# Performance work log

Measured on AMD Instinct MI355X. Metric: run time of the kernel, lower is better.

The kernel has to match this reference:

```python
"""Hybrid bidirectional encoder block: parallel head groups (2-D neighbourhood attention + windowed GQA with sinks) and a conv-gated MLP, all adaLN-modulated.

Inputs:
  x        (BATCH, SEQ, D_MODEL) float32 residual stream
  c        (BATCH, D_MODEL) float32 per-sequence conditioning vector
  per-layer parameters stacked on a leading DEPTH axis
Output:
  (BATCH, SEQ, D_MODEL) float32
"""
import jax, jax.numpy as jnp
from jax import lax

D_MODEL = 1024
BATCH = 16
SEQ = 2048
DEPTH = 1

HEAD_DIM = 64
NA_HEADS = 8
NA_WIDTH = NA_HEADS * HEAD_DIM
GRID_W = 64
NA_ROWS_MAX = 8
NA_COLS = 16
SW_HEADS = 8
SW_KV_HEADS = 2
SW_GROUP = SW_HEADS // SW_KV_HEADS
SW_WIDTH = SW_HEADS * HEAD_DIM
SW_KV_WIDTH = SW_KV_HEADS * HEAD_DIM
SW_WINDOW = 128
SW_BLOCK = 128
MIX_WIDTH = NA_WIDTH + SW_WIDTH
IN_WIDTH = 3 * NA_WIDTH + SW_WIDTH + 2 * SW_KV_WIDTH
D_FF = 2816
CONV_W = 3
ROPE_THETA = 10000.0
EPS = 1e-6
NEG = -1e30


def rmsnorm(x, g):
    xf = x.astype(jnp.float32)
    y = xf * lax.rsqrt(jnp.mean(xf * xf, axis=-1, keepdims=True) + EPS)
    return (y * g.astype(jnp.float32)).astype(x.dtype)


def rope(t, pos):
    half = HEAD_DIM // 2
    inv = ROPE_THETA ** (-jnp.arange(half, dtype=jnp.float32) / half)
    ang = pos.astype(jnp.float32)[:, None] * inv[None, :]
    cos = jnp.cos(ang)[None, :, None, :].astype(t.dtype)
    sin = jnp.sin(ang)[None, :, None, :].astype(t.dtype)
    t1, t2 = t[..., :half], t[..., half:]
    return jnp.concatenate([t1 * cos - t2 * sin, t2 * cos + t1 * sin], axis=-1)


def neighbourhood_attention(q, k, v, rpb):
    B, S = q.shape[0], q.shape[1]
    rows = S // GRID_W
    wr = min(NA_ROWS_MAX, rows)

    def grid(t):
        return t.reshape(B, rows, GRID_W, NA_HEADS, HEAD_DIM).transpose(0, 3, 1, 2, 4)

    r = jnp.arange(rows)
    rs = jnp.clip(r - wr // 2, 0, rows - wr)
    row_idx = rs[:, None] + jnp.arange(wr)[None, :]
    kb = jnp.take(grid(k), row_idx, axis=2).reshape(B, NA_HEADS, rows, wr * GRID_W, HEAD_DIM)
    vb = jnp.take(grid(v), row_idx, axis=2).reshape(B, NA_HEADS, rows, wr * GRID_W, HEAD_DIM)

    col = jnp.arange(GRID_W)
    cs = jnp.clip(col - NA_COLS // 2, 0, GRID_W - NA_COLS)
    col_ok = (col[None, :] >= cs[:, None]) & (col[None, :] < cs[:, None] + NA_COLS)
    dc = jnp.clip(col[None, :] - col[:, None] + NA_COLS - 1, 0, 2 * NA_COLS - 2)
    dr = row_idx - r[:, None] + NA_ROWS_MAX - 1
    bias = rpb[:, dr[:, None, :, None], dc[None, :, None, :]]
    bias = jnp.where(col_ok[None, None, :, None, :], bias.astype(jnp.float32), NEG)
    bias = bias.reshape(NA_HEADS, rows, GRID_W, wr * GRID_W)

    s = jnp.einsum('bhrqd,bhrkd->bhrqk', grid(q), kb,
                   preferred_element_type=jnp.float32) * (HEAD_DIM ** -0.5) + bias[None]
    p = jax.nn.softmax(s, axis=-1).astype(v.dtype)
    o = jnp.einsum('bhrqk,bhrkd->bhrqd', p, vb)
    return o.transpose(0, 2, 3, 1, 4).reshape(B, S, NA_WIDTH)


def window_sink_attention(q, k, v, sink):
    B, S = q.shape[0], q.shape[1]
    nb = S // SW_BLOCK
    qb = q.reshape(B, nb, SW_BLOCK, SW_KV_HEADS, SW_GROUP, HEAD_DIM)

    def band(t):
        tp = jnp.pad(t, ((0, 0), (SW_BLOCK, SW_BLOCK), (0, 0), (0, 0)))
        tp = tp.reshape(B, nb + 2, SW_BLOCK, SW_KV_HEADS, HEAD_DIM)
        return jnp.concatenate([tp[:, :-2], tp[:, 1:-1], tp[:, 2:]], axis=2)

    kw, vw = band(k), band(v)
    blk = jnp.arange(nb)[:, None] * SW_BLOCK
    qpos = blk + jnp.arange(SW_BLOCK)[None, :]
    kpos = blk - SW_BLOCK + jnp.arange(3 * SW_BLOCK)[None, :]
    ok = (jnp.abs(qpos[:, :, None] - kpos[:, None, :]) <= SW_WINDOW) \
        & ((kpos >= 0) & (kpos < S))[:, None, :]

    s = jnp.einsum('bnqhgd,bnkhd->bhgnqk', qb, kw,
                   preferred_element_type=jnp.float32) * (HEAD_DIM ** -0.5)
    s = jnp.where(ok[None, None, None], s, NEG)
    sk = sink.astype(jnp.float32).reshape(1, SW_KV_HEADS, SW_GROUP, 1, 1)
    m = jnp.maximum(jnp.max(s, axis=-1), sk)
    p = jnp.exp(s - m[..., None])
    den = jnp.sum(p, axis=-1) + jnp.exp(sk - m)
    p = (p / den[..., None]).astype(v.dtype)
    o = jnp.einsum('bhgnqk,bnkhd->bnqhgd', p, vw)
    return o.reshape(B, S, SW_WIDTH)


def setup_inputs(seed: int = 0) -> dict:
    key = jax.random.key(seed)
    ks = jax.random.split(key, 20)
    L, D = DEPTH, D_MODEL

    def nrm(k, shape, scale):
        return jax.random.normal(k, shape, jnp.float32) * scale

    return {
        "x": nrm(ks[0], (BATCH, SEQ, D), 1.0),
        "c": nrm(ks[1], (BATCH, D), 1.0),
        "w_ada": nrm(ks[2], (L, D, 6 * D), 0.5 * D ** -0.5),
        "b_ada": nrm(ks[3], (L, 6 * D), 0.02),
        "g_attn": 1.0 + nrm(ks[4], (L, D), 0.02),
        "w_in": nrm(ks[5], (L, D, IN_WIDTH), D ** -0.5),
        "na_rpb": nrm(ks[6], (L, NA_HEADS, 2 * NA_ROWS_MAX - 1, 2 * NA_COLS - 1), 0.1),
        "sw_sink": nrm(ks[7], (L, SW_HEADS), 0.5),
        "g_na_out": 1.0 + nrm(ks[8], (L, NA_WIDTH), 0.02),
        "g_sw_out": 1.0 + nrm(ks[9], (L, SW_WIDTH), 0.02),
        "w_out": nrm(ks[10], (L, MIX_WIDTH, D), MIX_WIDTH ** -0.5),
        "g_ffn": 1.0 + nrm(ks[11], (L, D), 0.02),
        "w_up": nrm(ks[12], (L, D, 2 * D_FF), D ** -0.5),
        "conv_w": nrm(ks[13], (L, CONV_W, D_FF), CONV_W ** -0.5),
        "conv_b": nrm(ks[14], (L, D_FF), 0.02),
        "w_down": nrm(ks[15], (L, D_FF, D), D_FF ** -0.5),
        "g_final": 1.0 + nrm(ks[16], (D,), 0.02),
    }


def reference(x, c, w_ada, b_ada, g_attn, w_in, na_rpb, sw_sink, g_na_out, g_sw_out,
              w_out, g_ffn, w_up, conv_w, conv_b, w_down, g_final):
    S = x.shape[1]
    pos = jnp.arange(S)
    splits = [NA_WIDTH, 2 * NA_WIDTH, 3 * NA_WIDTH, 3 * NA_WIDTH + SW_WIDTH,
              3 * NA_WIDTH + SW_WIDTH + SW_KV_WIDTH]
    for l in range(DEPTH):
        mod = jax.nn.silu(c) @ w_ada[l] + b_ada[l]
        shift_a, scale_a, gate_a, shift_f, scale_f, gate_f = [
            m[:, None, :] for m in jnp.split(mod, 6, axis=-1)]

        h = rmsnorm(x, g_attn[l]) * (1.0 + scale_a) + shift_a
        proj = h @ w_in[l]
        qa, ka, va, qb, kb, vb = jnp.split(proj, splits, axis=-1)
        Bn = x.shape[0]
        qa = qa.reshape(Bn, S, NA_HEADS, HEAD_DIM)
        ka = ka.reshape(Bn, S, NA_HEADS, HEAD_DIM)
        va = va.reshape(Bn, S, NA_HEADS, HEAD_DIM)
        qb = rope(qb.reshape(Bn, S, SW_HEADS, HEAD_DIM), pos)
        kb = rope(kb.reshape(Bn, S, SW_KV_HEADS, HEAD_DIM), pos)
        vb = vb.reshape(Bn, S, SW_KV_HEADS, HEAD_DIM)

        o_a = rmsnorm(neighbourhood_attention(qa, ka, va, na_rpb[l]), g_na_out[l])
        o_b = rmsnorm(window_sink_attention(qb, kb, vb, sw_sink[l]), g_sw_out[l])
        mix = jnp.concatenate([o_a, o_b], axis=-1) @ w_out[l]
        x = x + gate_a * mix

        h = rmsnorm(x, g_ffn[l]) * (1.0 + scale_f) + shift_f
        val, gt = jnp.split(h @ w_up[l], 2, axis=-1)
        gp = jnp.pad(gt, ((0, 0), (1, 1), (0, 0)))
        cw = conv_w[l]
        gc = gp[:, :-2] * cw[0] + gp[:, 1:-1] * cw[1] + gp[:, 2:] * cw[2] + conv_b[l]
        x = x + gate_f * ((jax.nn.silu(gc) * val) @ w_down[l])
    return rmsnorm(x, g_final)
```

## Files before the change

### kernel.hip

```cpp
#include <hip/hip_runtime.h>
#include <hip/hip_cooperative_groups.h>
#include <cstdio>
#include <cstdint>
namespace cg = cooperative_groups;
namespace pg8 {
#define PG8_LAS __attribute__((address_space(3)))
typedef unsigned short bf16_t;
typedef short bf16x8 __attribute__((ext_vector_type(8)));
typedef float f32x4 __attribute__((ext_vector_type(4)));
typedef unsigned u32x4 __attribute__((ext_vector_type(4)));
constexpr int BM = 256, BK = 64, HALF = 128, HTB = HALF * BK * 2  , STAGE_BYTES = 8 * HTB, NXCD = 8, WGM = 8;

__host__ __device__ __forceinline__ int lds_byte(int r, int c) { const int st = (r >> 4) * 2 + (c >> 5), rr = r & 15, cc = c & 31, ob = rr * 64 + cc * 2; return st * 1024 + (ob ^ (((ob >> 9) & 1) << 5)); }
__host__ __device__ __forceinline__ void stage_rc(int b, int& R, int& C) { const int st = b / 1024, sb = b % 1024, swz = sb ^ (((sb >> 9) & 1) << 5); R = (st >> 1) * 16 + swz / 64; C = (st & 1) * 32 + (swz % 64) / 2; }
__host__ __device__ __forceinline__ int perm32(int rho) { const int n = rho >> 4, i = rho & 15; return 8 * (i >> 2) + 4 * n + (i & 3); }

struct Unit { int pm, pn; };
struct Gemm { const bf16_t* A; const bf16_t* Bt; int M, N, K; };

struct StaticOrder {
    int nM, nN, nwg, G, c;
    __host__ __device__ void init(int M, int N, int G_, int c_) { nM = M / BM; nN = N / BM; nwg = nM * nN; G = G_; c = c_; }
    __host__ __device__ bool next(int i, Unit& u) const {
        const long L = (long)i * G + c; if (L >= nwg) return false;
// ... 271 lines not shown
                float* sb = SB + ((size_t)(chunk * 2 + (fr == 15 ? 1 : 0)) * 3) * 2816 + ff0;
#pragma unroll
                for (int n = 0; n < 2; ++n) { *(f32x4*)(sb + 4 * n) = (f32x4){bG[4 * n], bG[4 * n + 1], bG[4 * n + 2], bG[4 * n + 3]}; *(f32x4*)(sb + 2816 + 4 * n) = (f32x4){bV[4 * n], bV[4 * n + 1], bV[4 * n + 2], bV[4 * n + 3]};
                    *(f32x4*)(sb + 5632 + 4 * n) = (f32x4){bC[4 * n], bC[4 * n + 1], bC[4 * n + 2], bC[4 * n + 3]}; }
            }
        }
    }
};
}
using namespace pg8;
#define LAS PG8_LAS
typedef float f32x16 __attribute__((ext_vector_type(16)));
typedef short s16x4 __attribute__((ext_vector_type(4)));
typedef short v4i16_t __attribute__((ext_vector_type(4)));
typedef unsigned u32x2 __attribute__((ext_vector_type(2)));

constexpr int NB = 16, SEQ = 2048, DM = 1024, MTOK = NB * SEQ, NIN = 2304, DFF = 2816, NUP = 5632;
constexpr float EPS = 1e-6f;
constexpr size_t MiB = 1u << 20;
constexpr size_t WS_BAR = 0, BAR_ZERO_BYTES = 16384;
constexpr size_t WS_MOD = 1 * MiB, WS_COS = 2 * MiB, WS_SIN = 2 * MiB + 512 * 1024, WS_WIN = 4 * MiB, WS_WOUT = 10 * MiB, WS_WUP = 12 * MiB, WS_WDN = 24 * MiB;
constexpr size_t WS_H = 32 * MiB, WS_PROJ = 96 * MiB, WS_AO = 240 * MiB, WS_ACT = 96 * MiB  , WS_SB = 304 * MiB, WS_X1B = 346 * MiB, WS_END = 410 * MiB;
static_assert(WS_ACT + (size_t)MTOK * DFF * 2 <= WS_SB && WS_SB + (size_t)512 * 2 * 3 * DFF * 4 <= WS_END, "ws map");
constexpr int LDS_BYTES = 147456, LDS_BARST_OFF = 131072;
constexpr int ATT_BIAS_OFF = 0, ATT_BSTR = 640, ATT_V_OFF = 20480, ATT_VROW = 192, ATT_VBUF = 32 * ATT_VROW, ATT_RED_OFF = ATT_V_OFF + 8 * 2 * ATT_VBUF;
static_assert(ATT_RED_OFF + 2 * 8 * 64 * 4 <= LDS_BYTES, "attention LDS");

__device__ __forceinline__ float wave_sum(float v) {
#pragma unroll
    for (int o = 1; o < 64; o <<= 1) v += __shfl_xor(v, o);
    return v;
}
__device__ __forceinline__ s16x4 vtr(unsigned a) { return __builtin_bit_cast(s16x4, __builtin_amdgcn_ds_read_tr16_b64_v4i16((LAS v4i16_t*)(a))); }
__device__ __forceinline__ f32x16 mfma32(bf16x8 a, bf16x8 b, f32x16 c) { return __builtin_amdgcn_mfma_f32_32x32x16_bf16(a, b, c, 0, 0, 0); }
__device__ __forceinline__ bf16x8 pack8(float a0, float a1, float a2, float a3, float a4, float a5, float a6, float a7) {
    u32x4 w; w.x = cvt_pk_bf16(a0, a1); w.y = cvt_pk_bf16(a2, a3); w.z = cvt_pk_bf16(a4, a5); w.w = cvt_pk_bf16(a6, a7); return __builtin_bit_cast(bf16x8, w);
}
struct NaXf {
    const LAS float* bt; int kc0;
    template <int QUAD> __device__ __forceinline__ void apply(f32x16& s) const {
#pragma unroll
        for (int i = 0; i < 16; ++i) { const int a = i >> 2, b = i & 3, ap = QUAD ? 0 : a, ra = QUAD ? a : 0;
            const float bias = bt[ra * 31 + 8 * ap + b]; const bool ok = (unsigned)(kc0 + 8 * ap + b) < 16u; s[i] = ok ? s[i] + bias : -1e30f; }
    }
};
struct SwXf {
    int mode, ql, h, dq;
    __device__ __forceinline__ void apply(f32x16& s) const {
        {
#pragma unroll
            for (int i = 0; i < 16; ++i) { const int kb = 8 * (i >> 2) + 4 * h + (i & 3); const int d = dq + kb - ql; const bool ok = (d >= -128) && (d <= 128); s[i] = ok ? s[i] : -1e30f; }
        }
    }
};
struct AttnSt { f32x16 o0, o1; float m, l; };
__device__ __forceinline__ void attn_softmax_pv(f32x16& s, AttnSt& st, unsigned vaddr) {
    float mx = s[0];
#pragma unroll
    for (int i = 1; i < 16; ++i) mx = fmaxf(mx, s[i]);
    mx = fmaxf(mx, __shfl_xor(mx, 32));
    const float mn = fmaxf(st.m, mx), al = __builtin_amdgcn_exp2f(st.m - mn); st.m = mn;
    float ps = 0.f;
#pragma unroll
    for (int i = 0; i < 16; ++i) { s[i] = __builtin_amdgcn_exp2f(s[i] - mn); ps += s[i]; }
    st.l = st.l * al + ps; st.o0 = st.o0 * al; st.o1 = st.o1 * al;
    const bf16x8 p0 = pack8(s[0], s[1], s[2], s[3], s[4], s[5], s[6], s[7]), p1 = pack8(s[8], s[9], s[10], s[11], s[12], s[13], s[14], s[15]);
    bf16x8 a[2][2];
#pragma unroll
    for (int db = 0; db < 2; ++db)
#pragma unroll
        for (int ks = 0; ks < 2; ++ks) { const s16x4 lo = vtr(vaddr + ks * 16 * ATT_VROW + db * 64), hi = vtr(vaddr + ks * 16 * ATT_VROW + 8 * ATT_VROW + db * 64);
            a[db][ks] = (bf16x8){lo[0], lo[1], lo[2], lo[3], hi[0], hi[1], hi[2], hi[3]}; }
    st.o0 = mfma32(a[0][0], p0, st.o0); st.o0 = mfma32(a[0][1], p1, st.o0);
    st.o1 = mfma32(a[1][0], p0, st.o1); st.o1 = mfma32(a[1][1], p1, st.o1);
}
struct BlkDesc { int base, hs; };
__device__ __forceinline__ void load_k(bf16x8 (&kf)[4], const bf16_t* proj, int koff, const BlkDesc& d, int ql, int h) {
    const bf16_t* p = proj + (size_t)(d.base + (d.hs ? (ql & 7) + (ql >> 3) * 64 : ql)) * NIN + koff + 32 * h;
#pragma unroll
    for (int kk = 0; kk < 4; ++kk) kf[kk] = *(const bf16x8*)(p + 8 * kk);
}
__device__ __forceinline__ void load_v(u32x4 (&vf)[4], const bf16_t* proj, int voff, const BlkDesc& d, int lane) {
#pragma unroll
    for (int i = 0; i < 4; ++i) { const int x = 8 * i + (lane >> 3); vf[i] = *(const u32x4*)(proj + (size_t)(d.base + (d.hs ? (x & 7) + (x >> 3) * 64 : x)) * NIN + voff + 8 * (lane & 7)); }
}
__device__ __forceinline__ void store_v(LAS unsigned char* vb, const u32x4 (&vf)[4], int lane) {
#pragma unroll
    for (int i = 0; i < 4; ++i) *(LAS u32x4*)(vb + (8 * i + (lane >> 3)) * ATT_VROW + 16 * (lane & 7)) = vf[i];
}

struct UnitId { int valid, swp, b, sub; };
__device__ __forceinline__ UnitId unit_id(int it, int G, int bid) {
    UnitId d; const int u = it * G + bid; d.valid = (u < 1536) ? 1 : 0; const int q3 = u / 3, r3 = u - 3 * q3;
    d.swp = (r3 == 2) ? 1 : 0;
    if (d.swp) { d.b = q3 >> 5; d.sub = q3 & 31; } else { const int idx = q3 * 2 + r3; d.b = idx >> 6; d.sub = idx & 63; }
    return d;
}
struct UnitPre { int valid, tokq, qoff, koff, voff; BlkDesc d0; };
__device__ __forceinline__ UnitPre unit_pre(int it, int G, int bid, int wave, int ql) {
    UnitPre p; const UnitId d = unit_id(it, G, bid); p.valid = d.valid;
    if (!d.swp) { const int r = d.sub >> 1, jp = d.sub & 1, rs = min(max(r - 4, 0), 24);
        p.tokq = d.b * SEQ + r * 64 + 32 * jp + ql; p.qoff = wave * 64; p.koff = 512 + wave * 64; p.voff = 1024 + wave * 64; p.d0.base = d.b * SEQ + rs * 64 + 32 * jp; p.d0.hs = 0; }
    else { const int q0 = 64 * d.sub, kvh = wave >> 2, tlo = max(0, (128 - q0) / 32);
        p.tokq = d.b * SEQ + q0 + ql; p.qoff = 1536 + wave * 64; p.koff = 2048 + kvh * 64; p.voff = 2176 + kvh * 64; p.d0.base = d.b * SEQ + q0 - 128 + 32 * tlo; p.d0.hs = 0; }
    return p;
}
__device__ __forceinline__ f32x16 qk_scores(const bf16x8 (&kf)[4], const bf16x8 (&qf)[4]) {
    f32x16 s;
#pragma unroll
    for (int e = 0; e < 16; ++e) s[e] = 0.f;
#pragma unroll
    for (int kk = 0; kk < 4; ++kk) s = mfma32(kf[kk], qf[kk], s);
    return s;
}
__device__ __forceinline__ float attn_norm_l(AttnSt& st) {
    const float lt = st.l + __shfl_xor(st.l, 32), inv = 1.f / lt;
    float ss = 0.f;
#pragma unroll
    for (int i = 0; i < 16; ++i) { st.o0[i] *= inv; st.o1[i] *= inv; ss += st.o0[i] * st.o0[i] + st.o1[i] * st.o1[i]; }
    return ss + __shfl_xor(ss, 32);
}
__device__ __forceinline__ void attn_store(const AttnSt& st, float rn, bf16_t* op) {
#pragma unroll
    for (int a = 0; a < 4; ++a) {
        u32x2 w0, w1;
        w0.x = cvt_pk_bf16(st.o0[4 * a] * rn, st.o0[4 * a + 1] * rn); w0.y = cvt_pk_bf16(st.o0[4 * a + 2] * rn, st.o0[4 * a + 3] * rn);
        w1.x = cvt_pk_bf16(st.o1[4 * a] * rn, st.o1[4 * a + 1] * rn); w1.y = cvt_pk_bf16(st.o1[4 * a + 2] * rn, st.o1[4 * a + 3] * rn);
        *(u32x2*)(op + 8 * a) = w0; *(u32x2*)(op + 32 + 8 * a) = w1;
    }
}
__device__ __forceinline__ void attn_phase(LAS unsigned char* lds, const bf16_t* __restrict__ proj, bf16_t* __restrict__ ao, const float* __restrict__ rpb, const float* __restrict__ sink) {
    const int tid = threadIdx.x, wave = __builtin_amdgcn_readfirstlane(tid >> 6), lane = tid & 63, ql = lane & 31, h = lane >> 5;
    const int G = gridDim.x, bid = blockIdx.x;
    LAS float* btab = (LAS float*)(lds + ATT_BIAS_OFF);
    LAS unsigned char* vbuf = lds + ATT_V_OFF + wave * 2 * ATT_VBUF;
    LAS float* red = (LAS float*)(lds + ATT_RED_OFF);
    bf16x8 qf[4], kf[4], kn[4]; u32x4 vf[4];
    { const UnitPre p = unit_pre(0, G, bid, wave, ql);
      if (p.valid) {
#pragma unroll
          for (int kk = 0; kk < 4; ++kk) qf[kk] = *(const bf16x8*)(proj + (size_t)p.tokq * NIN + p.qoff + 32 * h + 8 * kk);
          load_k(kf, proj, p.koff, p.d0, ql, h); load_v(vf, proj, p.voff, p.d0, lane); } }
#pragma unroll
    for (int i0 = 0; i0 < 8 * ATT_BSTR; i0 += 512) { const int i = i0 + tid, hh = i / ATT_BSTR, j = i % ATT_BSTR - 64; const bool okb = (j >= 0 && j < 465); const float v = rpb[okb ? hh * 465 + j : 0]; btab[i] = okb ? v * LOG2E : 0.f; }
    __syncthreads();
    const int g4 = lane >> 4, i16 = lane & 15;
    const unsigned trb = (unsigned)((4 * (g4 >> 1) + (i16 >> 2)) * ATT_VROW + (16 * (g4 & 1) + 4 * (i16 & 3)) * 2);
    const unsigned vb0 = (unsigned)(size_t)vbuf;
    for (int it = 0;; ++it) {
        const UnitId ud = unit_id(it, G, bid); if (!ud.valid) break;
        const int b = ud.b, sub = ud.sub;
        AttnSt st, stB;
#pragma unroll
        for (int i = 0; i < 16; ++i) { st.o0[i] = 0.f; st.o1[i] = 0.f; stB.o0[i] = 0.f; stB.o1[i] = 0.f; }
        stB.m = 0.f; stB.l = 1.f;
        int tokq, goff;
        store_v(vbuf, vf, lane);
        if (!ud.swp) {
            const int r = sub >> 1, jp = sub & 1, rs = min(max(r - 4, 0), 24), qcol = 32 * jp + ql, cs = min(max(qcol - 8, 0), 48), cq0 = jp ? 24 : 32;
            tokq = b * SEQ + r * 64 + qcol; goff = 0;
            const int koff = 512 + wave * 64, voff = 1024 + wave * 64;
            st.m = -1e30f; st.l = 0.f;
            const LAS float* bt0 = btab + wave * ATT_BSTR + 64;
            auto desc = [&](int i) { BlkDesc d; if (i < 8) { d.base = b * SEQ + (rs + i) * 64 + 32 * jp; d.hs = 0; } else { d.base = b * SEQ + (rs + 4 * (i - 8)) * 64 + cq0; d.hs = 1; } return d; };
            for (int i = 0; i < 10; ++i) {
                if (i + 1 < 10) { const BlkDesc d = desc(i + 1); load_k(kn, proj, koff, d, ql, h); load_v(vf, proj, voff, d, lane); }
                f32x16 s = qk_scores(kf, qf);
                if (i < 8) { const int R = rs + i, c0 = 32 * jp; NaXf xf{bt0 + (R - r + 7) * 31 + (c0 + 4 * h - qcol + 15), c0 + 4 * h - cs}; xf.apply<0>(s); }
                else { const int R = rs + 4 * (i - 8); NaXf xf{bt0 + (R - r + 7) * 31 + (cq0 + 4 * h - qcol + 15), cq0 + 4 * h - cs}; xf.apply<1>(s); }
                attn_softmax_pv(s, st, vb0 + (unsigned)((i & 1) * ATT_VBUF) + trb);
                if (i + 1 < 10) { store_v(vbuf + ((i + 1) & 1) * ATT_VBUF, vf, lane);
#pragma unroll
                    for (int kk = 0; kk < 4; ++kk) kf[kk] = kn[kk]; }
            }
        } else {
            const int q0 = 64 * sub; tokq = b * SEQ + q0 + ql; goff = 512;
            const int kvh = wave >> 2, koff = 2048 + kvh * 64, voff = 2176 + kvh * 64;
            bf16x8 qB[4];
#pragma unroll
            for (int kk = 0; kk < 4; ++kk) qB[kk] = *(const bf16x8*)(proj + (size_t)(tokq + 32) * NIN + 1536 + wave * 64 + 32 * h + 8 * kk);
            st.m = sink[wave] * LOG2E; st.l = (h == 0) ? 1.f : 0.f; stB.m = st.m; stB.l = st.l;
            const int tlo = max(0, (128 - q0) / 32), thi = min(9, (SEQ - 1 - (q0 - 128)) / 32);
            for (int t = tlo, i = 0; t <= thi; ++t, ++i) {
                if (t + 1 <= thi) { BlkDesc d; d.base = b * SEQ + q0 - 128 + 32 * (t + 1); d.hs = 0; load_k(kn, proj, koff, d, ql, h); load_v(vf, proj, voff, d, lane); }
                const unsigned va = vb0 + (unsigned)((i & 1) * ATT_VBUF) + trb;
                if (t <= 8) { f32x16 s = qk_scores(kf, qf); if (t == 0 || t == 8) { SwXf xf{0, ql, h, 32 * t - 128}; xf.apply(s); } attn_softmax_pv(s, st, va); }
                if (t >= 1) { f32x16 s = qk_scores(kf, qB); if (t == 1 || t == 9) { SwXf xf{0, ql, h, 32 * t - 160}; xf.apply(s); } attn_softmax_pv(s, stB, va); }
                if (t + 1 <= thi) { store_v(vbuf + ((i + 1) & 1) * ATT_VBUF, vf, lane);
#pragma unroll
                    for (int kk = 0; kk < 4; ++kk) kf[kk] = kn[kk]; }
            }
        }
        bf16x8 qn[4];
        const UnitPre pn = unit_pre(it + 1, G, bid, wave, ql);
        if (pn.valid) {
#pragma unroll
            for (int kk = 0; kk < 4; ++kk) qn[kk] = *(const bf16x8*)(proj + (size_t)pn.tokq * NIN + pn.qoff + 32 * h + 8 * kk);
            load_k(kn, proj, pn.koff, pn.d0, ql, h); load_v(vf, proj, pn.voff, pn.d0, lane); }
        const float ssA = attn_norm_l(st), ssB = ud.swp ? attn_norm_l(stB) : 0.f;
        LAS float* rp = red + (it & 1) * 512;
        if (h == 0) { rp[wave * 64 + ql] = ssA; rp[wave * 64 + 32 + ql] = ssB; }
        __syncthreads();
        float totA = 0.f, totB = 0.f;
#pragma unroll
        for (int w = 0; w < 8; ++w) { totA += rp[w * 64 + ql]; totB += rp[w * 64 + 32 + ql]; }
        bf16_t* op = ao + (size_t)tokq * DM + goff + wave * 64 + 4 * h;
        attn_store(st, 1.f / sqrtf(totA * (1.f / 512.f) + EPS), op);
        if (ud.swp) attn_store(stB, 1.f / sqrtf(totB * (1.f / 512.f) + EPS), op + (size_t)32 * DM);
        if (pn.valid) {
#pragma unroll
            for (int kk = 0; kk < 4; ++kk) { qf[kk] = qn[kk]; kf[kk] = kn[kk]; } }
    }
    __syncthreads();
}

#define XB_TMO      128
#define XB_XCNT(j)  (256  + 64 * (j))
#define XB_XSUB(j)  (1280 + 64 * (j))
#define XB_XGEN(j)  (2304 + 64 * (j))
#define XB_TOP      3328
#define XB_TOPGEN   3392
#define XCD_BAR_WORDS 3456
#define XB_SPIN_CAP (1u << 18)

__device__ __forceinline__ unsigned xb_ld(unsigned* p)              { return __hip_atomic_load(p, __ATOMIC_RELAXED, __HIP_MEMORY_SCOPE_AGENT); }
__device__ __forceinline__ unsigned xb_add(unsigned* p, unsigned v) { return __hip_atomic_fetch_add(p, v, __ATOMIC_RELAXED, __HIP_MEMORY_SCOPE_AGENT); }
__device__ __forceinline__ unsigned xb_xcc_id() { return (unsigned)__builtin_amdgcn_s_getreg((3 << 11) | 20) & 0xFu; }
#define XB_SPIN(cond, bar) do { unsigned _sp = 0; while (cond) { __builtin_amdgcn_s_sleep(1); \
    if ((++_sp & 255u) == 0u) { if (xb_ld(&(bar)[XB_TMO])) break; if (_sp > XB_SPIN_CAP) { atomicAdd(&(bar)[XB_TMO], 1u); break; } } } } while (0)

struct XcdBarrier {
    unsigned* bar; unsigned x;
    volatile LAS unsigned* st;
};

__device__ __forceinline__ XcdBarrier xcd_barrier_post(unsigned* bar, volatile LAS unsigned* st) {
    XcdBarrier b; b.bar = bar; b.x = xb_xcc_id(); b.st = st;
    if (threadIdx.x == 0) (void)xb_add(&bar[XB_XCNT(b.x)], 1u);
    return b;
}
__device__ __forceinline__ void xcd_barrier_complete(unsigned* bar, unsigned x, unsigned& nloc, unsigned& nx) {
    const unsigned G = gridDim.x * gridDim.y * gridDim.z;
    unsigned sum, cnt, mine, sp = 0u;
    for (;;) {
        sum = 0u; cnt = 0u; mine = 0u;
#pragma unroll
        for (unsigned j = 0; j < 16; ++j) { const unsigned c = xb_ld(&bar[XB_XCNT(j)]); sum += c; cnt += (c > 0u) ? 1u : 0u; mine = (j == x) ? c : mine; }
        if (sum == G) break;
        __builtin_amdgcn_s_sleep(1);
        if ((++sp & 255u) == 0u) { if (xb_ld(&bar[XB_TMO])) break; if (sp > XB_SPIN_CAP) { atomicAdd(&bar[XB_TMO], 1u); break; } }
    }
    nloc = mine > 0u ? mine : 1u; nx = cnt > 0u ? cnt : 1u;
}

__device__ __forceinline__ void xcd_barrier(const XcdBarrier& b) {
    asm volatile("s_waitcnt vmcnt(0)" ::: "memory");
    __syncthreads();
    if (threadIdx.x == 0) {
        unsigned* bar = b.bar;
        __builtin_amdgcn_s_waitcnt(0);
        unsigned nloc = b.st[0], nx = b.st[1];
        if (nloc == 0u) { xcd_barrier_complete(bar, b.x, nloc, nx); b.st[0] = nloc; b.st[1] = nx; }
        const unsigned old = xb_add(&bar[XB_XSUB(b.x)], 1u);
        const unsigned gen = old / nloc;
        if (old + 1u == (gen + 1u) * nloc) {
            __builtin_amdgcn_fence(__ATOMIC_RELEASE, "agent");
            asm volatile("s_waitcnt vmcnt(0)" ::: "memory");
            const unsigned og = xb_add(&bar[XB_TOP], 1u);
            const unsigned tg = og / nx;
            if (og + 1u == (tg + 1u) * nx) xb_add(&bar[XB_TOPGEN], 1u);
            else XB_SPIN(xb_ld(&bar[XB_TOPGEN]) == tg, bar);
            __builtin_amdgcn_fence(__ATOMIC_ACQUIRE, "agent");
            xb_add(&bar[XB_XGEN(b.x)], 1u);
            asm volatile("s_waitcnt vmcnt(0)" ::: "memory");
        } else {
            XB_SPIN(xb_ld(&bar[XB_XGEN(b.x)]) == gen, bar);
            __builtin_amdgcn_fence(__ATOMIC_ACQUIRE, "agent");
            asm volatile("s_waitcnt vmcnt(0)" ::: "memory");
        }
    }
    __syncthreads();
}


__device__ __forceinline__ unsigned f2bf(float f) { unsigned u = __builtin_bit_cast(unsigned, f); return (u + 0x7fffu + ((u >> 16) & 1u)) >> 16; }
__device__ __forceinline__ unsigned pk2(float lo, float hi) { return f2bf(lo) | (f2bf(hi) << 16); }
template <int MAP> __device__ __forceinline__ int rowmap(int n) {
    if (MAP == 1) { if (n < 1536 || n >= 2176) return n; const int e = n - 1536, hh = e >> 6, d = e & 63, dd = d & 31, Gq = dd >> 2, i = dd & 3; return 1536 + 64 * hh + 8 * Gq + (d >= 32 ? 4 : 0) + i; }
    if (MAP == 2) { const int g = (n >= DFF) ? 1 : 0, ff = n - g * DFF; return 256 * (ff >> 7) + 128 * g + (ff & 127); }
    return n;
}
template <int MAP> __device__ __forceinline__ void transpose_item(const float* __restrict__ W, int K, int N, bf16_t* __restrict__ WT, const float* __restrict__ kscale, LAS float* scr, int item, int lane) {
    const int nblk = N / 32, kb = item / nblk, nb = item % nblk, k0 = 64 * kb, n0 = 32 * nb;
#pragma unroll
    for (int i = 0; i < 32; ++i) { const int kk = 2 * i + (lane >> 5); float v = W[(size_t)(k0 + kk) * N + n0 + (lane & 31)]; if (kscale) v *= kscale[k0 + kk]; scr[kk * 33 + (lane & 31)] = v; }
    asm volatile("s_waitcnt lgkmcnt(0)" ::: "memory");
    const int c = lane & 7;
#pragma unroll
    for (int j = 0; j < 4; ++j) { const int n = (lane >> 3) + 8 * j; const LAS float* s = scr + (8 * c) * 33 + n;
        u32x4 o; o.x = pk2(s[0 * 33], s[1 * 33]); o.y = pk2(s[2 * 33], s[3 * 33]); o.z = pk2(s[4 * 33], s[5 * 33]); o.w = pk2(s[6 * 33], s[7 * 33]);
        *(u32x4*)(WT + (size_t)rowmap<MAP>(n0 + n) * K + k0 + 8 * c) = o; }
    asm volatile("s_waitcnt lgkmcnt(0)" ::: "memory");
}
template <int MODE> __device__ __forceinline__ void row_phase(const float* src, bf16_t* dst, float* io, const float* __restrict__ g, const float* __restrict__ mod, int shift_off, int scale_off) {
    const int lane = threadIdx.x & 63, gw = blockIdx.x * 8 + (threadIdx.x >> 6), NGW = gridDim.x * 8, rpw = MTOK / NGW, m_beg = gw * rpw, m_end = (gw == NGW - 1) ? MTOK : m_beg + rpw;
    const float* base = (MODE == 0) ? src : io;
    for (int m0 = m_beg; m0 < m_end; m0 += 4) {
        f32x4 cur[4][4];
#pragma unroll
        for (int r = 0; r < 4; ++r)
#pragma unroll
            for (int j = 0; j < 4; ++j) cur[r][j] = ((const f32x4*)(base + (size_t)min(m0 + r, MTOK - 1) * DM) + lane)[64 * j];
        const int b = m0 >> 11;
        f32x4 gv[4], sc[4], sh[4];
#pragma unroll
        for (int j = 0; j < 4; ++j) { const int c = 4 * lane + 256 * j; gv[j] = *(const f32x4*)(g + c);
            if (MODE == 0) { sc[j] = *(const f32x4*)(mod + b * 6144 + scale_off + c) + 1.f; sh[j] = *(const f32x4*)(mod + b * 6144 + shift_off + c); } }
        float ss[4];
#pragma unroll
        for (int r = 0; r < 4; ++r) { ss[r] = 0.f;
#pragma unroll
            for (int j = 0; j < 4; ++j) { const f32x4 v = cur[r][j]; ss[r] += (v.x * v.x + v.y * v.y) + (v.z * v.z + v.w * v.w); } }
#pragma unroll
        for (int o = 1; o < 64; o <<= 1) {
#pragma unroll
            for (int r = 0; r < 4; ++r) ss[r] += __shfl_xor(ss[r], o); }
#pragma unroll
        for (int r = 0; r < 4; ++r) {
            const int m = m0 + r; if (m >= m_end) break;
            const float rstd = 1.f / sqrtf(ss[r] * (1.f / DM) + EPS);
            if (MODE == 0) { unsigned long long* o8 = (unsigned long long*)(dst + (size_t)m * DM) + lane;
#pragma unroll
                for (int j = 0; j < 4; ++j) { const f32x4 y = cur[r][j] * rstd * gv[j] * sc[j] + sh[j]; o8[64 * j] = (unsigned long long)(cvt_pk_bf16(y.x, y.y)) | ((unsigned long long)cvt_pk_bf16(y.z, y.w) << 32); } }
            else { f32x4* xr = (f32x4*)(io + (size_t)m * DM) + lane;
#pragma unroll
                for (int j = 0; j < 4; ++j) xr[64 * j] = cur[r][j] * rstd * gv[j]; }
        }
    }
}
template <int MODE> __device__ __forceinline__ void row_phase_b16(const bf16_t* src, bf16_t* dst, float* outf, const float* __restrict__ g, const float* __restrict__ mod, int shift_off, int scale_off) {
    const int lane = threadIdx.x & 63, gw = blockIdx.x * 8 + (threadIdx.x >> 6), NGW = gridDim.x * 8, rpw = MTOK / NGW, m_beg = gw * rpw, m_end = (gw == NGW - 1) ? MTOK : m_beg + rpw;
    for (int m0 = m_beg; m0 < m_end; m0 += 4) {
        u32x4 raw[4][2];
#pragma unroll
        for (int r = 0; r < 4; ++r) { const bf16_t* p = src + (size_t)min(m0 + r, MTOK - 1) * DM + 8 * lane; raw[r][0] = *(const u32x4*)p; raw[r][1] = *(const u32x4*)(p + 512); }
        const int b = m0 >> 11;
        f32x4 gv[4], sc[4], sh[4];
#pragma unroll
        for (int j = 0; j < 4; ++j) { const int c = (j >> 1) * 512 + 8 * lane + 4 * (j & 1); gv[j] = *(const f32x4*)(g + c);
            if (MODE == 0) { sc[j] = *(const f32x4*)(mod + b * 6144 + scale_off + c) + 1.f; sh[j] = *(const f32x4*)(mod + b * 6144 + shift_off + c); } }
        f32x4 cur[4][4]; float ss[4];
#pragma unroll
        for (int r = 0; r < 4; ++r) { ss[r] = 0.f;
#pragma unroll
            for (int j = 0; j < 4; ++j) { const unsigned w0 = raw[r][j >> 1][2 * (j & 1)], w1 = raw[r][j >> 1][2 * (j & 1) + 1];
                const f32x4 v = (f32x4){__builtin_bit_cast(float, w0 << 16), __builtin_bit_cast(float, w0 & 0xffff0000u), __builtin_bit_cast(float, w1 << 16), __builtin_bit_cast(float, w1 & 0xffff0000u)};
                cur[r][j] = v; ss[r] += (v.x * v.x + v.y * v.y) + (v.z * v.z + v.w * v.w); } }
#pragma unroll
        for (int o = 1; o < 64; o <<= 1) {
#pragma unroll
            for (int r = 0; r < 4; ++r) ss[r] += __shfl_xor(ss[r], o); }
#pragma unroll
        for (int r = 0; r < 4; ++r) {
            const int m = m0 + r; if (m >= m_end) break;
            const float rstd = 1.f / sqrtf(ss[r] * (1.f / DM) + EPS);
            if (MODE == 0) {
#pragma unroll
                for (int hf = 0; hf < 2; ++hf) { const f32x4 y0 = cur[r][2 * hf] * rstd * gv[2 * hf] * sc[2 * hf] + sh[2 * hf], y1 = cur[r][2 * hf + 1] * rstd * gv[2 * hf + 1] * sc[2 * hf + 1] + sh[2 * hf + 1];
                    u32x4 w; w.x = cvt_pk_bf16(y0.x, y0.y); w.y = cvt_pk_bf16(y0.z, y0.w); w.z = cvt_pk_bf16(y1.x, y1.y); w.w = cvt_pk_bf16(y1.z, y1.w);
                    *(u32x4*)(dst + (size_t)m * DM + hf * 512 + 8 * lane) = w; } }
            else {
#pragma unroll
                for (int j = 0; j < 4; ++j) *(f32x4*)(outf + (size_t)m * DM + (j >> 1) * 512 + 8 * lane + 4 * (j & 1)) = cur[r][j] * rstd * gv[j]; }
        }
    }
}
__device__ __forceinline__ void fixup_panel(int pm, const float* __restrict__ SB, bf16_t* ACT, const float* __restrict__ cw) {
    constexpr int NITEM = 8 * (DFF / 4);
#pragma unroll 1
    for (int e0 = threadIdx.x; e0 < NITEM; e0 += 4 * 512) {
        f32x4 gc[4], val[4], nbr[4], wv[4];
#pragma unroll
        for (int q = 0; q < 4; ++q) {
            const int e = min(e0 + q * 512, NITEM - 1), rr = e / (DFF / 4), c4 = (e % (DFF / 4)) * 4, chunk = 4 * pm + (rr >> 1), which = rr & 1;
            const float* sb = SB + ((size_t)(chunk * 2 + which) * 3) * DFF + c4;
            gc[q] = *(const f32x4*)sb; val[q] = *(const f32x4*)(sb + DFF);
            const bool has = which == 0 ? ((chunk & 31) != 0) : ((chunk & 31) != 31);
            const int nchunk = has ? (which == 0 ? chunk - 1 : chunk + 1) : chunk;
            nbr[q] = *(const f32x4*)(SB + ((size_t)(nchunk * 2 + (which ^ 1)) * 3 + 2) * DFF + c4);
            wv[q] = *(const f32x4*)(cw + (which == 0 ? 0 : 2 * DFF) + c4);
            if (!has) wv[q] = (f32x4){0.f, 0.f, 0.f, 0.f};
        }
#pragma unroll
        for (int q = 0; q < 4; ++q) {
            const int e = e0 + q * 512; if (e >= NITEM) break;
            const int rr = e / (DFF / 4), c4 = (e % (DFF / 4)) * 4, chunk = 4 * pm + (rr >> 1), which = rr & 1;
            const f32x4 g2 = gc[q] + wv[q] * nbr[q];
            float a[4];
#pragma unroll
            for (int j = 0; j < 4; ++j) a[j] = g2[j] * val[q][j] * __builtin_amdgcn_rcpf(1.f + __builtin_amdgcn_exp2f(-LOG2E * g2[j]));
            u32x2 w; w.x = cvt_pk_bf16(a[0], a[1]); w.y = cvt_pk_bf16(a[2], a[3]);
            *(u32x2*)(ACT + (size_t)(chunk * 64 + which * 63) * DFF + c4) = w;
        }
    }
}

struct Args { const float* in[17]; float* out; unsigned char* ws; int ph_lo, ph_hi; };
static_assert(sizeof(Args) == 17 * 8 + 8 + 8 + 8, "Args has no padding");

__global__ void __launch_bounds__(512, 2) fwd_megakernel(Args args) {
    extern __shared__ __attribute__((aligned(16))) unsigned char lds_raw[];
    LAS unsigned char* lds = (LAS unsigned char*)lds_raw;
    cg::grid_group grid = cg::this_grid();
    const int tid = threadIdx.x, wave = __builtin_amdgcn_readfirstlane(tid >> 6), lane = tid & 63, G = gridDim.x, bid = blockIdx.x;
    const float* x = args.in[0]; const float* cvec = args.in[1]; const float* w_ada = args.in[2]; const float* b_ada = args.in[3]; const float* g_attn = args.in[4];
    const float* w_in = args.in[5]; const float* rpb = args.in[6]; const float* sink = args.in[7]; const float* g_na = args.in[8]; const float* g_sw = args.in[9];
    const float* w_out = args.in[10]; const float* g_ffn = args.in[11]; const float* w_up = args.in[12]; const float* conv_w = args.in[13]; const float* conv_b = args.in[14];
    const float* w_down = args.in[15]; const float* g_final = args.in[16];
    unsigned char* ws = args.ws; float* out = args.out;
    float* mod = (float*)(ws + WS_MOD); float* costab = (float*)(ws + WS_COS); float* sintab = (float*)(ws + WS_SIN);
    bf16_t* Win = (bf16_t*)(ws + WS_WIN); bf16_t* Wout = (bf16_t*)(ws + WS_WOUT); bf16_t* Wup = (bf16_t*)(ws + WS_WUP); bf16_t* Wdn = (bf16_t*)(ws + WS_WDN);
    bf16_t* H = (bf16_t*)(ws + WS_H); bf16_t* PROJ = (bf16_t*)(ws + WS_PROJ); bf16_t* AO = (bf16_t*)(ws + WS_AO); bf16_t* ACT = (bf16_t*)(ws + WS_ACT); float* SB = (float*)(ws + WS_SB); bf16_t* X1B = (bf16_t*)(ws + WS_X1B);
    const int lo = args.ph_lo, hi = args.ph_hi;
    volatile LAS unsigned* barst = (volatile LAS unsigned*)(lds + LDS_BARST_OFF);
    if (tid < 2) barst[tid] = 0u;
    __syncthreads();
    XcdBarrier xbar = xcd_barrier_post((unsigned*)(ws + WS_BAR), barst);
#define IN(k) (lo <= (k) && (k) < hi)
#define SEAM(k) do { if (IN(k) && IN((k) + 1)) { if (args.ph_hi > 1000) grid.sync(); else xcd_barrier(xbar); } } while (0)

    if (IN(0)) {
        {
            const int gi = bid * 512 + tid;
            for (int e = gi; e < SEQ * 32; e += G * 512) { const int pos = e >> 5, f = e & 31;
                const float inv = powf(10000.f, -(float)f / 32.f); const float ang = (float)pos * inv;
                costab[e] = cosf(ang); sintab[e] = sinf(ang); }
        }
        if (bid < 192) {
            LAS float* sc = (LAS float*)lds; LAS float* red = (LAS float*)(lds + 65536);
#pragma unroll 8
            for (int i = tid; i < NB * DM; i += 512) { const float v = cvec[i]; sc[i] = v / (1.f + __expf(-v)); }
            __syncthreads();
            const int n0 = 32 * bid, col = lane & 31, par = lane >> 5;
            float acc[16];
#pragma unroll
            for (int b = 0; b < 16; ++b) acc[b] = 0.f;
            const float* wp = w_ada + n0 + col;
#pragma unroll 8
            for (int kk = 0; kk < 64; ++kk) { const int k = wave * 128 + kk * 2 + par; const float w = wp[(size_t)k * 6144];
#pragma unroll
                for (int b = 0; b < 16; ++b) acc[b] += sc[b * DM + k] * w; }
#pragma unroll
            for (int b = 0; b < 16; ++b) red[((wave * 2 + par) * 16 + b) * 32 + col] = acc[b];
            __syncthreads();
            { const int b = tid >> 5, cc = tid & 31; float s = b_ada[n0 + cc];
#pragma unroll
              for (int g = 0; g < 16; ++g) s += red[(g * 16 + b) * 32 + cc];
              mod[b * 6144 + n0 + cc] = s; }
            __syncthreads();
        }
        {
            LAS float* scr = (LAS float*)(lds + wave * 16384);
            constexpr int I_IN = (DM / 64) * (NIN / 32), I_OUT = (DM / 64) * (DM / 32), I_UP = (DM / 64) * (NUP / 32), I_DN = (DFF / 64) * (DM / 32);
            const bool late_up = (G == 256);
            const int nit = I_IN + I_OUT + I_DN + (late_up ? 0 : I_UP);
            int first, step, lim;
            if (late_up) { constexpr int NFREE = 4 * 512;
                if (bid >= 192) { first = (bid - 192) * 8 + wave; step = 512; lim = NFREE; } else { first = NFREE + bid * 8 + wave; step = 1536; lim = nit; } }
            else { first = bid * 8 + wave; step = G * 8; lim = nit; }
            for (int it = first; it < lim; it += step) {
                int r = it;
                if (r < I_IN) { transpose_item<1>(w_in, DM, NIN, Win, nullptr, scr, r, lane); continue; } r -= I_IN;
                if (r < I_OUT) { const int kb = r / (DM / 32); transpose_item<0>(w_out, DM, DM, Wout, (kb < 8) ? g_na : (g_sw - 512), scr, r, lane); continue; } r -= I_OUT;
                if (r < I_DN) { transpose_item<0>(w_down, DFF, DM, Wdn, nullptr, scr, r, lane); continue; } r -= I_DN;
                transpose_item<2>(w_up, DM, NUP, Wup, nullptr, scr, r, lane);
            }
        }
    }
    SEAM(0);
    if (IN(1)) row_phase<0>(x, H, nullptr, g_attn, mod, 0, 1024);
    SEAM(1);
    if (IN(2)) {
        Gemm g{H, Win, MTOK, NIN, DM}; StaticOrder S; S.init(MTOK, NIN, G, bid);
        EpiIn E{PROJ, costab, sintab};
        gemm_phase<EpiIn, StaticOrder, true, true>(lds, g, S, E);
        if (G == 256 && bid >= 128) {
            __syncthreads();
            LAS float* scr = (LAS float*)(lds + wave * 16384);
            for (int r = (bid - 128) * 8 + wave; r < (DM / 64) * (NUP / 32); r += 1024) transpose_item<2>(w_up, DM, NUP, Wup, nullptr, scr, r, lane);
        }
    }
    SEAM(2);
    if (IN(3)) attn_phase(lds, PROJ, AO, rpb, sink);
    SEAM(3);
    if (IN(4)) {
        Gemm g{AO, Wout, MTOK, DM, DM}; StaticOrder S; S.init(MTOK, DM, G, bid);
        EpiResB<false> E{x, X1B, mod + 2048};
        gemm_phase<EpiResB<false>, StaticOrder, true, true>(lds, g, S, E);
    }
    SEAM(4);
    if (IN(5)) row_phase_b16<0>(X1B, H, nullptr, g_ffn, mod, 3072, 4096);
    SEAM(5);
    if (IN(6)) {
        Gemm g{H, Wup, MTOK, NUP, DM}; StaticOrder S; S.init(MTOK, NUP, G, bid);
        EpiUp E{ACT, SB, conv_w, conv_b};
        gemm_phase<EpiUp, StaticOrder, true, true, true>(lds, g, S, E);
    }
    SEAM(6);
    if (IN(7)) {
        StaticOrder S; S.init(MTOK, DM, G, bid);
        { Unit u; for (int i = 0; S.next(i, u); ++i) fixup_panel(u.pm, SB, ACT, conv_w); }
        __threadfence(); __syncthreads();
        Gemm g{ACT, Wdn, MTOK, DM, DFF};
        EpiResB<true> E{X1B, X1B, mod + 5120};
        gemm_phase<EpiResB<true>, StaticOrder, true, true>(lds, g, S, E);
    }
    SEAM(7);
    if (IN(8)) row_phase_b16<1>(X1B, nullptr, out, g_final, nullptr, 0, 0);
#undef IN
#undef SEAM
}

#ifndef N_LAUNCH_SPLIT
#define N_LAUNCH_SPLIT 0
#endif
extern "C" void kernel_launch(void* const* d_in, const int* in_sizes, int n_in, void* d_out, int out_size, void* d_ws, size_t ws_size, hipStream_t stream) {
    static int grid_blocks = 0;
    if (grid_blocks == 0) {
        if (n_in != 17 || out_size != MTOK * DM || ws_size < WS_END) { fprintf(stderr, "kernel_launch: unexpected shapes (n_in %d out %d ws %zu)\n", n_in, out_size, ws_size); grid_blocks = -1; return; }
        int dev = 0, cus = 0, per_cu = 0;
        hipGetDevice(&dev); hipDeviceGetAttribute(&cus, hipDeviceAttributeMultiprocessorCount, dev);
        if (hipFuncSetAttribute((const void*)fwd_megakernel, hipFuncAttributeMaxDynamicSharedMemorySize, LDS_BYTES) != hipSuccess) { fprintf(stderr, "kernel_launch: hipFuncSetAttribute failed\n"); grid_blocks = -1; return; }
        if (hipOccupancyMaxActiveBlocksPerMultiprocessor(&per_cu, (const void*)fwd_megakernel, 512, LDS_BYTES) != hipSuccess || per_cu < 1) { fprintf(stderr, "kernel_launch: occupancy query failed (%d)\n", per_cu); per_cu = 1; (void)hipGetLastError(); }
        grid_blocks = cus * per_cu; if (grid_blocks > 256) grid_blocks = 256;
        fprintf(stderr, "kernel_launch: %d CUs x %d blocks -> grid %d\n", cus, per_cu, grid_blocks);
    }
    if (grid_blocks < 0) return;
    if (hipMemsetAsync((char*)d_ws + WS_BAR, 0, BAR_ZERO_BYTES, stream) != hipSuccess) { fprintf(stderr, "kernel_launch: memset failed\n"); return; }
    Args a{};
    for (int i = 0; i < 17; ++i) a.in[i] = (const float*)d_in[i];
    a.out = (float*)d_out; a.ws = (unsigned char*)d_ws;
#if N_LAUNCH_SPLIT
    for (int p = 0; p < 9; ++p) { a.ph_lo = p; a.ph_hi = p + 1; void* kargs[] = {&a};
        hipError_t e = hipLaunchCooperativeKernel((const void*)fwd_megakernel, dim3(grid_blocks), dim3(512), kargs, LDS_BYTES, stream);
        if (e != hipSuccess) { fprintf(stderr, "cooperative launch (phase %d) failed: %s\n", p, hipGetErrorString(e)); return; } }
#else
    a.ph_lo = 0; a.ph_hi = 9; void* kargs[] = {&a};
    hipError_t e = hipLaunchCooperativeKernel((const void*)fwd_megakernel, dim3(grid_blocks), dim3(512), kargs, LDS_BYTES, stream);
    if (e != hipSuccess) fprintf(stderr, "cooperative launch failed: %s (grid %d)\n", hipGetErrorString(e), grid_blocks);
#endif
}
```

Before: 1.140 ms.

## Double-buffer weight transpose loads and move all early transposes to idle blocks

Weight fp32->bf16 transpose work is now software-pipelined: each wave loads the next 64x32 tile into registers while converting and storing the current one through LDS, so global load latency overlaps the previous item's processing. When G==256, the early transpose items that used to be spread across blocks 0-191 are all assigned to blocks 192-255, which are otherwise idle in the adaLN phase. This raises register pressure with two 32-float buffers and concentrates more transpose work on fewer blocks, which could lengthen that phase if those blocks become the critical path.

```diff
diff --git a/kernel.hip b/kernel.hip
--- a/kernel.hip
+++ b/kernel.hip
@@ -597,6 +597,30 @@
         *(u32x4*)(WT + (size_t)rowmap<MAP>(n0 + n) * K + k0 + 8 * c) = o; }
     asm volatile("s_waitcnt lgkmcnt(0)" ::: "memory");
 }
+struct CvItem { const float* W; bf16_t* WT; const float* ks; int K, N, map, item; };
+__device__ __forceinline__ void cv_load(float (&v)[32], const CvItem& c, int lane) {
+    const int nblk = c.N / 32, kb = c.item / nblk, nb = c.item - kb * nblk, k0 = 64 * kb, n0 = 32 * nb;
+    const float* p = c.W + (size_t)(k0 + (lane >> 5)) * c.N + n0 + (lane & 31);
+#pragma unroll
+    for (int i = 0; i < 32; ++i) v[i] = p[(size_t)(2 * i) * c.N];
+}
+__device__ __forceinline__ void cv_finish(const float (&v)[32], const CvItem& c, LAS float* scr, int lane) {
+    const int nblk = c.N / 32, kb = c.item / nblk, nb = c.item - kb * nblk, k0 = 64 * kb, n0 = 32 * nb;
+    if (c.ks) {
+#pragma unroll
+        for (int i = 0; i < 32; ++i) { const int kk = 2 * i + (lane >> 5); scr[kk * 33 + (lane & 31)] = v[i] * c.ks[k0 + kk]; } }
+    else {
+#pragma unroll
+        for (int i = 0; i < 32; ++i) { const int kk = 2 * i + (lane >> 5); scr[kk * 33 + (lane & 31)] = v[i]; } }
+    asm volatile("s_waitcnt lgkmcnt(0)" ::: "memory");
+    const int cc = lane & 7;
+#pragma unroll
+    for (int j = 0; j < 4; ++j) { const int n = (lane >> 3) + 8 * j; const LAS float* sp = scr + (8 * cc) * 33 + n;
+        u32x4 o; o.x = pk2(sp[0 * 33], sp[1 * 33]); o.y = pk2(sp[2 * 33], sp[3 * 33]); o.z = pk2(sp[4 * 33], sp[5 * 33]); o.w = pk2(sp[6 * 33], sp[7 * 33]);
+        const int nn = n0 + n, row = (c.map == 1) ? rowmap<1>(nn) : ((c.map == 2) ? rowmap<2>(nn) : nn);
+        *(u32x4*)(c.WT + (size_t)row * c.K + k0 + 8 * cc) = o; }
+    asm volatile("s_waitcnt lgkmcnt(0)" ::: "memory");
+}
 template <int MODE> __device__ __forceinline__ void row_phase(const float* src, bf16_t* dst, float* io, const float* __restrict__ g, const float* __restrict__ mod, int shift_off, int scale_off) {
     const int lane = threadIdx.x & 63, gw = blockIdx.x * 8 + (threadIdx.x >> 6), NGW = gridDim.x * 8, rpw = MTOK / NGW, m_beg = gw * rpw, m_end = (gw == NGW - 1) ? MTOK : m_beg + rpw;
     const float* base = (MODE == 0) ? src : io;
@@ -760,15 +784,28 @@
             const bool late_up = (G == 256);
             const int nit = I_IN + I_OUT + I_DN + (late_up ? 0 : I_UP);
             int first, step, lim;
-            if (late_up) { constexpr int NFREE = 4 * 512;
-                if (bid >= 192) { first = (bid - 192) * 8 + wave; step = 512; lim = NFREE; } else { first = NFREE + bid * 8 + wave; step = 1536; lim = nit; } }
+            if (late_up) { if (bid >= 192) { first = (bid - 192) * 8 + wave; step = 512; lim = nit; } else { first = 0; step = 1; lim = 0; } }
             else { first = bid * 8 + wave; step = G * 8; lim = nit; }
-            for (int it = first; it < lim; it += step) {
-                int r = it;
-                if (r < I_IN) { transpose_item<1>(w_in, DM, NIN, Win, nullptr, scr, r, lane); continue; } r -= I_IN;
-                if (r < I_OUT) { const int kb = r / (DM / 32); transpose_item<0>(w_out, DM, DM, Wout, (kb < 8) ? g_na : (g_sw - 512), scr, r, lane); continue; } r -= I_OUT;
-                if (r < I_DN) { transpose_item<0>(w_down, DFF, DM, Wdn, nullptr, scr, r, lane); continue; } r -= I_DN;
-                transpose_item<2>(w_up, DM, NUP, Wup, nullptr, scr, r, lane);
+            auto mk = [&](int it) { CvItem c; int r = it;
+                if (r < I_IN) { c.W = w_in; c.WT = Win; c.ks = nullptr; c.K = DM; c.N = NIN; c.map = 1; c.item = r; return c; } r -= I_IN;
+                if (r < I_OUT) { const int kb = r / (DM / 32); c.W = w_out; c.WT = Wout; c.ks = (kb < 8) ? g_na : (g_sw - 512); c.K = DM; c.N = DM; c.map = 0; c.item = r; return c; } r -= I_OUT;
+                if (r < I_DN) { c.W = w_down; c.WT = Wdn; c.ks = nullptr; c.K = DFF; c.N = DM; c.map = 0; c.item = r; return c; } r -= I_DN;
+                c.W = w_up; c.WT = Wup; c.ks = nullptr; c.K = DM; c.N = NUP; c.map = 2; c.item = r; return c; };
+            if (first < lim) {
+                float va[32], vb[32];
+                CvItem ca = mk(first), cb = ca; cv_load(va, ca, lane);
+#pragma unroll 1
+                for (int it = first;;) {
+                    const int i1 = it + step; const bool m1 = i1 < lim;
+                    if (m1) { cb = mk(i1); cv_load(vb, cb, lane); }
+                    cv_finish(va, ca, scr, lane);
+                    if (!m1) break;
+                    const int i2 = i1 + step; const bool m2 = i2 < lim;
+                    if (m2) { ca = mk(i2); cv_load(va, ca, lane); }
+                    cv_finish(vb, cb, scr, lane);
+                    if (!m2) break;
+                    it = i2;
+                }
             }
         }
     }
@@ -782,7 +819,21 @@
         if (G == 256 && bid >= 128) {
             __syncthreads();
             LAS float* scr = (LAS float*)(lds + wave * 16384);
-            for (int r = (bid - 128) * 8 + wave; r < (DM / 64) * (NUP / 32); r += 1024) transpose_item<2>(w_up, DM, NUP, Wup, nullptr, scr, r, lane);
+            constexpr int I_UPc = (DM / 64) * (NUP / 32);
+            float va[32], vb[32];
+            CvItem ca{w_up, Wup, nullptr, DM, NUP, 2, (bid - 128) * 8 + wave}, cb = ca;
+            cv_load(va, ca, lane);
+#pragma unroll 1
+            for (;;) {
+                const bool m1 = ca.item + 1024 < I_UPc;
+                if (m1) { cb.item = ca.item + 1024; cv_load(vb, cb, lane); }
+                cv_finish(va, ca, scr, lane);
+                if (!m1) break;
+                const bool m2 = cb.item + 1024 < I_UPc;
+                if (m2) { ca.item = cb.item + 1024; cv_load(va, ca, lane); }
+                cv_finish(vb, cb, scr, lane);
+                if (!m2) break;
+            }
         }
     }
     SEAM(2);
```

New measurement: 1.134 ms. Within noise of the previous version (-0.5%).
